# Kernel tuning notes

Hardware: AMD Instinct MI355X
Metric: run time of the kernel (lower is better)

## Reference

```python
"""One inference step (DEPTH layers) of a hybrid decoder with Hymba-style parallel head groups.

Each layer:
  adaLN(c) -> shift/scale/gate for two sub-layers
  h = RMSNorm(x)*(1+scale1)+shift1
  one combined input projection h @ w_in -> columns split into
     stick-breaking attention group (8 heads x 64): q, k, v   (QK-norm on q, k)
     HGRN2 group (8 heads, key/expand dim 64, value dim 64): q, f, i, g
  stick-breaking attention (strictly causal, no softmax, no positions), beta = sigmoid(q.k/sqrt(d) + b_head)
  HGRN2 gated linear recurrence S_t = diag(f_t) S_{t-1} + (1-f_t) i_t^T, o_t = S_t^T q_t,
     per-head gated RMSNorm with silu(g)
  concat group outputs -> one output projection -> x += gate1 * .
  squared-ReLU MLP on RMSNorm(x)*(1+scale2)+shift2 -> x += gate2 * .

Inputs:
  x_prompt (BATCH, SEQ, D_MODEL), x_sample (DEC_BATCH, DEC_SEQ, D_MODEL)
  cache_k, cache_v (DEPTH, N_PHYS_PAGES, PAGE_SIZE, 8, 64)  paged stick-breaking K (post QK-norm) / V
  state_hgrn (DEPTH, DEC_BATCH, 8, 64, 64)                 HGRN2 recurrent matrix state
  page_table (DEC_BATCH, PAST_LEN // PAGE_SIZE) int32
  c_prompt (BATCH, D_MODEL), c_sample (DEC_BATCH, D_MODEL)
  weights (see setup_inputs)
Output tuple:
  (y_prompt (BATCH, SEQ, D_MODEL),
   y_sample (DEC_BATCH, DEC_SEQ, D_MODEL),
   k_prompt (DEPTH, BATCH, SEQ, 8, 64), v_prompt (DEPTH, BATCH, SEQ, 8, 64),
   k_sample (DEPTH, DEC_BATCH, DEC_SEQ, 8, 64), v_sample (DEPTH, DEC_BATCH, DEC_SEQ, 8, 64),
   state_hgrn_prompt (DEPTH, BATCH, 8, 64, 64), state_hgrn_sample (DEPTH, DEC_BATCH, 8, 64, 64))
"""
import math
import jax, jax.numpy as jnp
from jax import lax

D_MODEL = 1024
BATCH = 8
SEQ = 2048
DEPTH = 1
DEC_BATCH = 128
DEC_SEQ = 4
PAST_LEN = 2048
PAGE_SIZE = 128

N_HEADS_SB = 8
HEAD_DIM = 64
SB_WIDTH = N_HEADS_SB * HEAD_DIM
SB_SCALE = HEAD_DIM ** -0.5
SB_BIAS_INIT = -8.0
Q_BLOCK = 128
N_HEADS_HG = 8
HG_KEY_DIM = 64
HG_VAL_DIM = 64
HG_QK = N_HEADS_HG * HG_KEY_DIM
HG_V = N_HEADS_HG * HG_VAL_DIM
HG_CHUNK = 64
MIX_WIDTH = SB_WIDTH + HG_V
N_IN = 3 * SB_WIDTH + 2 * HG_QK + 2 * HG_V
SPLITS = (SB_WIDTH, 2 * SB_WIDTH, 3 * SB_WIDTH, 3 * SB_WIDTH + HG_QK,
          3 * SB_WIDTH + 2 * HG_QK, 3 * SB_WIDTH + 2 * HG_QK + HG_V)
D_FF = 4 * D_MODEL
N_ADA = 6
EPS = 1e-6
F32 = jnp.float32


def rms_norm(x, g):
    xf = x.astype(F32)
    y = xf * lax.rsqrt(jnp.mean(xf * xf, axis=-1, keepdims=True) + EPS)
    return (y * g.astype(F32)).astype(x.dtype)


def stick_breaking(q, k, v, q_pos, bias):
    """q (B,Tq,H,D); k,v (B,Tk,H,D) at key positions 0..Tk-1; q_pos (Tq,) absolute; bias (H,).
    A[t,s] = beta[t,s] * prod_{s<j<t} (1-beta[t,j]), beta = sigmoid(q.k/sqrt(d) + bias), s<t."""
    z = jnp.einsum('bthd,bshd->bhts', q.astype(F32), k.astype(F32)) * SB_SCALE \
        + bias.astype(F32)[None, :, None, None]
    valid = jnp.arange(k.shape[1])[None, :] < q_pos[:, None]
    log_1m = jnp.where(valid, jax.nn.log_sigmoid(-z), 0.0)
    rev = lax.cumsum(log_1m, axis=3, reverse=True)
    tail = jnp.concatenate([rev[..., 1:], jnp.zeros_like(rev[..., :1])], axis=-1)
    w = jnp.where(valid, jnp.exp(jax.nn.log_sigmoid(z) + tail), 0.0)
    return jnp.einsum('bhts,bshd->bthd', w, v.astype(F32))


def hgrn2_chunked(q, k, v, log_f, s0):
    """Per-token causal recurrence S_t = diag(f_t) S_{t-1} + k_t v_t^T, o_t = S_t^T q_t,
    evaluated chunkwise. q,k,log_f (B,T,H,DK); v (B,T,H,DV); s0 (B,H,DK,DV)."""
    B, T, H, DK = q.shape
    C = math.gcd(T, HG_CHUNK)
    n = T // C
    rs = lambda a: a.reshape(B, n, C, H, a.shape[-1])
    q, k, v, g = rs(q), rs(k), rs(v), rs(log_f)
    b = jnp.cumsum(g, axis=2)
    b_last = b[:, :, -1:]
    q_dec = q * jnp.exp(b)
    k_dec = k * jnp.exp(-b)
    causal = jnp.tril(jnp.ones((C, C), dtype=bool))
    att = jnp.where(causal, jnp.einsum('bnthk,bnshk->bnhts', q_dec, k_dec), 0.0)
    o_intra = jnp.einsum('bnhts,bnshv->bnthv', att, v)
    d_state = jnp.einsum('bnshk,bnshv->bnhkv', k * jnp.exp(b_last - b), v)
    decay = jnp.exp(b_last[:, :, 0])

    def step(S, inp):
        dS, dec = inp
        return dec[..., None] * S + dS, S

    s_final, s_start = lax.scan(step, s0, (jnp.swapaxes(d_state, 0, 1), jnp.swapaxes(decay, 0, 1)))
    s_start = jnp.swapaxes(s_start, 0, 1)
    o_inter = jnp.einsum('bnthk,bnhkv->bnthv', q_dec, s_start)
    return (o_intra + o_inter).reshape(B, T, H, v.shape[-1]), s_final


def decoder_layer(x, c, w_ada, b_ada, n1, n2, w_in, qg, kg, sb_b, lb, hg_out_g, w_out, w_up, w_down,
                  k_past, v_past, s0):
    B, T, _ = x.shape
    ada = (jax.nn.silu(c) @ w_ada + b_ada)[:, None, :]
    sh1, sc1, g1, sh2, sc2, g2 = jnp.split(ada, N_ADA, axis=-1)
    h = rms_norm(x, n1) * (1 + sc1) + sh1
    proj = h @ w_in
    q_a, k_a, v_a, q_b, f_b, i_b, g_b = jnp.split(proj, SPLITS, axis=-1)
    q_a = rms_norm(q_a.reshape(B, T, N_HEADS_SB, HEAD_DIM), qg)
    k_a = rms_norm(k_a.reshape(B, T, N_HEADS_SB, HEAD_DIM), kg)
    v_a = v_a.reshape(B, T, N_HEADS_SB, HEAD_DIM)
    if k_past is None:
        nb = T // Q_BLOCK
        qb = jnp.swapaxes(q_a.reshape(B, nb, Q_BLOCK, N_HEADS_SB, HEAD_DIM), 0, 1)
        pos = jnp.arange(T).reshape(nb, Q_BLOCK)
        o_a = lax.map(lambda a: stick_breaking(a[0], k_a, v_a, a[1], sb_b), (qb, pos))
        o_a = jnp.swapaxes(o_a, 0, 1).reshape(B, T, SB_WIDTH)
    else:
        P = k_past.shape[1]
        k_all = jnp.concatenate([k_past.astype(k_a.dtype), k_a], axis=1)
        v_all = jnp.concatenate([v_past.astype(v_a.dtype), v_a], axis=1)
        o_a = stick_breaking(q_a, k_all, v_all, P + jnp.arange(T), sb_b).reshape(B, T, SB_WIDTH)
    f = lb + (1.0 - lb) * jax.nn.sigmoid(f_b.astype(F32))
    hq = jax.nn.silu(q_b.astype(F32)).reshape(B, T, N_HEADS_HG, HG_KEY_DIM)
    hk = (1.0 - f).reshape(B, T, N_HEADS_HG, HG_KEY_DIM)
    hlog_f = jnp.log(f).reshape(B, T, N_HEADS_HG, HG_KEY_DIM)
    hv = i_b.astype(F32).reshape(B, T, N_HEADS_HG, HG_VAL_DIM)
    o_b, s_new = hgrn2_chunked(hq, hk, hv, hlog_f, s0.astype(F32))
    o_b = rms_norm(o_b, hg_out_g) * jax.nn.silu(g_b.astype(F32)).reshape(B, T, N_HEADS_HG, HG_VAL_DIM)
    mix = jnp.concatenate([o_a.astype(x.dtype), o_b.reshape(B, T, HG_V).astype(x.dtype)], axis=-1) @ w_out
    x = x + g1 * mix
    h2 = rms_norm(x, n2) * (1 + sc2) + sh2
    x = x + g2 * (jnp.square(jax.nn.relu(h2 @ w_up)) @ w_down)
    return x, k_a, v_a, s_new.astype(x.dtype)


def setup_inputs(seed: int = 0) -> dict:
    key = jax.random.key(seed)
    ks = jax.random.split(key, 24)
    n_pages = PAST_LEN // PAGE_SIZE
    n_used = DEC_BATCH * n_pages
    n_phys = n_used + (n_used + 3) // 4
    nrm = lambda k, s, sc=1.0: jax.random.normal(k, s, F32) * sc
    perm = jax.random.permutation(ks[0], n_phys)
    page_table = perm[:n_used].reshape(DEC_BATCH, n_pages).astype(jnp.int32)
    return {
        "x_prompt": nrm(ks[1], (BATCH, SEQ, D_MODEL)),
        "x_sample": nrm(ks[2], (DEC_BATCH, DEC_SEQ, D_MODEL)),
        "cache_k": nrm(ks[3], (DEPTH, n_phys, PAGE_SIZE, N_HEADS_SB, HEAD_DIM)),
        "cache_v": nrm(ks[4], (DEPTH, n_phys, PAGE_SIZE, N_HEADS_SB, HEAD_DIM)),
        "state_hgrn": nrm(ks[5], (DEPTH, DEC_BATCH, N_HEADS_HG, HG_KEY_DIM, HG_VAL_DIM), 0.5),
        "page_table": page_table,
        "c_prompt": nrm(ks[6], (BATCH, D_MODEL)),
        "c_sample": nrm(ks[7], (DEC_BATCH, D_MODEL)),
        "w_ada": nrm(ks[8], (DEPTH, D_MODEL, N_ADA * D_MODEL), D_MODEL ** -0.5),
        "b_ada": nrm(ks[9], (DEPTH, N_ADA * D_MODEL), 0.02),
        "norm1_g": 1.0 + nrm(ks[10], (DEPTH, D_MODEL), 0.02),
        "norm2_g": 1.0 + nrm(ks[11], (DEPTH, D_MODEL), 0.02),
        "w_in": nrm(ks[12], (DEPTH, D_MODEL, N_IN), D_MODEL ** -0.5),
        "q_norm_g": 1.0 + nrm(ks[13], (DEPTH, HEAD_DIM), 0.02),
        "k_norm_g": 1.0 + nrm(ks[14], (DEPTH, HEAD_DIM), 0.02),
        "sb_bias": SB_BIAS_INIT + nrm(ks[20], (DEPTH, N_HEADS_SB), 0.1),
        "hg_lb_logits": nrm(ks[15], (DEPTH + 1, HG_QK), 0.1),
        "hg_out_g": 1.0 + nrm(ks[16], (DEPTH, HG_VAL_DIM), 0.02),
        "w_out": nrm(ks[17], (DEPTH, MIX_WIDTH, D_MODEL), MIX_WIDTH ** -0.5),
        "w_up": nrm(ks[18], (DEPTH, D_MODEL, D_FF), D_MODEL ** -0.5),
        "w_down": nrm(ks[19], (DEPTH, D_FF, D_MODEL), D_FF ** -0.5),
    }


def reference(x_prompt, x_sample, cache_k, cache_v, state_hgrn, page_table, c_prompt, c_sample,
              w_ada, b_ada, norm1_g, norm2_g, w_in, q_norm_g, k_norm_g, sb_bias, hg_lb_logits, hg_out_g,
              w_out, w_up, w_down):
    lb_sched = jnp.cumsum(jax.nn.softmax(hg_lb_logits.astype(F32), axis=0), axis=0)
    db = x_sample.shape[0]
    s0_prompt = jnp.zeros((x_prompt.shape[0], N_HEADS_HG, HG_KEY_DIM, HG_VAL_DIM), F32)
    y_p, y_s = x_prompt, x_sample
    kp, vp, ks_, vs_, sp, ss = [], [], [], [], [], []
    for l in range(DEPTH):
        lw = (w_ada[l], b_ada[l], norm1_g[l], norm2_g[l], w_in[l], q_norm_g[l], k_norm_g[l],
              sb_bias[l], lb_sched[l], hg_out_g[l], w_out[l], w_up[l], w_down[l])
        y_p, k_new, v_new, s_new = decoder_layer(y_p, c_prompt, *lw, None, None, s0_prompt)
        kp.append(k_new); vp.append(v_new); sp.append(s_new)
        k_past = cache_k[l][page_table].reshape(db, -1, N_HEADS_SB, HEAD_DIM)
        v_past = cache_v[l][page_table].reshape(db, -1, N_HEADS_SB, HEAD_DIM)
        y_s, k_new, v_new, s_new = decoder_layer(y_s, c_sample, *lw, k_past, v_past, state_hgrn[l])
        ks_.append(k_new); vs_.append(v_new); ss.append(s_new)
    return (y_p, y_s, jnp.stack(kp), jnp.stack(vp), jnp.stack(ks_), jnp.stack(vs_), jnp.stack(sp), jnp.stack(ss))
```

## Files before the change

### kernel.hip

```cpp
#include <hip/hip_runtime.h>
#include <cstdio>
#include <cstdint>
namespace cfg {
constexpr int DM = 1024, NP = 16384, NS = 512, MT = NP + NS, NIN = 3584, DFF = 4096, NADA = 6144, NADAROW = 136;
constexpr int SEQ = 2048, DB = 128, DSQ = 4, PAST = 2048, PAGE = 128, NPAGE = 16;
constexpr float EPS = 1e-6f;
constexpr float LOG2E = 1.4426950408889634f;
constexpr float QSCALE = 0.125f * LOG2E;
constexpr size_t O_Y = 0, O_KP = 17301504, O_VP = 25690112, O_KS = 34078720, O_VS = 34340864, O_SP = 34603008, O_SS = 34865152, O_END = 39059456;
}
namespace pg8 {
#define PG8_LAS __attribute__((address_space(3)))
typedef unsigned short bf16_t;
typedef short bf16x8 __attribute__((ext_vector_type(8)));
typedef float f32x4 __attribute__((ext_vector_type(4)));
typedef unsigned u32x4 __attribute__((ext_vector_type(4)));
constexpr int BM = 256, BK = 64, HALF = 128, HTB = HALF * BK * 2  , STAGE_BYTES = 8 * HTB, NXCD = 8, WGM = 8;

__host__ __device__ __forceinline__ int lds_byte(int r, int c) { const int st = (r >> 4) * 2 + (c >> 5), rr = r & 15, cc = c & 31, ob = rr * 64 + cc * 2; return st * 1024 + (ob ^ (((ob >> 9) & 1) << 5)); }
__host__ __device__ __forceinline__ void stage_rc(int b, int& R, int& C) { const int st = b / 1024, sb = b % 1024, swz = sb ^ (((sb >> 9) & 1) << 5); R = (st >> 1) * 16 + swz / 64; C = (st & 1) * 32 + (swz % 64) / 2; }
__host__ __device__ __forceinline__ int perm32(int rho) { const int n = rho >> 4, i = rho & 15; return 8 * (i >> 2) + 4 * n + (i & 3); }

struct Unit { int pm, pn; };
struct Gemm { const bf16_t* A; const bf16_t* Bt; int M, N, K; };

struct StaticOrder {
    int nM, nN, nwg, G, c;
    __host__ __device__ void init(int M, int N, int G_, int c_) { nM = M / BM; nN = N / BM; nwg = nM * nN; G = G_; c = c_; }
    __host__ __device__ bool next(int i, Unit& u) const {
        const long L = (long)i * G + c; if (L >= nwg) return false;
        int wgid = (int)L; { const int q = nwg / NXCD, r = nwg % NXCD, xcd = wgid % NXCD, off = wgid / NXCD; wgid = (xcd < r ? xcd * (q + 1) : r * (q + 1) + (xcd - r) * q) + off; }
        const int nig = WGM * nN, gid = wgid / nig, fm = gid * WGM, gsz = (nM - fm) < WGM ? (nM - fm) : WGM;
        u.pm = fm + ((wgid % nig) % gsz); u.pn = (wgid % nig) / gsz; return true;
    }
    __device__ __forceinline__ void a_ready(const Unit&) const {}
    __device__ __forceinline__ void done(const Unit&) const {}
};


__device__ __forceinline__ unsigned cvt_pk_bf16(float lo, float hi) { unsigned r; asm volatile("v_cvt_pk_bf16_f32 %0, %1, %2" : "=v"(r) : "v"(lo), "v"(hi)); return r; }
__device__ __forceinline__ float ex2(float x) { return __builtin_amdgcn_exp2f(x); }
__device__ __forceinline__ float rcpf_(float x) { return __builtin_amdgcn_rcpf(x); }
__device__ __forceinline__ float sigm(float x) { return rcpf_(1.0f + ex2(x * -1.4426950408889634f)); }
__device__ __forceinline__ u32x4 pack8(f32x4 a, f32x4 b) { u32x4 w; w.x = cvt_pk_bf16(a[0], a[1]); w.y = cvt_pk_bf16(a[2], a[3]); w.z = cvt_pk_bf16(b[0], b[1]); w.w = cvt_pk_bf16(b[2], b[3]); return w; }

struct EpiInProj {
    static constexpr bool PERM = true, AFTER_DRAIN = false;
    bf16_t *Qb, *Kb, *Vb, *HQ, *HV, *HG; float* LF; float* out; const float *qg, *kg, *lbl;
    __device__ __forceinline__ void operator()(const f32x4 (&acc)[2][2][4][2], const Unit& u, int wr, int wc, int fr, int fq) const {
        const int type = u.pn >> 1, head = (u.pn & 1) * 4 + wc;
        const int row0 = u.pm * BM + wr * 64 + fr;
        const int fcol = head * 64 + 8 * fq;
        const bool prompt = u.pm < cfg::NP / BM;
        if (type <= 1) {
            const float* g = type == 0 ? qg : kg;
            f32x4 gv[2][2];
#pragma unroll
// ... 229 lines not shown
#endif
constexpr int N_LAUNCHES = MK_N_LAUNCHES;
constexpr int NPHASE = 9;
using namespace cfg;

constexpr size_t MiB = 1u << 20;
constexpr size_t WS_CTL = 0, CTL_ZERO_BYTES = 1 * MiB;
constexpr size_t WS_WIN = 2 * MiB, WS_WOUT = 9 * MiB, WS_WUP = 11 * MiB, WS_WDN = 19 * MiB;
constexpr size_t WS_ADA = 27 * MiB;
constexpr size_t WS_DPO = 31 * MiB, WS_DPP = 34 * MiB;
constexpr size_t WS_H = 36 * MiB;
constexpr size_t WS_Q = 70 * MiB, WS_K = 87 * MiB, WS_V = 104 * MiB, WS_HQ = 121 * MiB, WS_HV = 138 * MiB, WS_HG = 155 * MiB;
constexpr size_t WS_LF = 172 * MiB;
constexpr size_t WS_MIX = 205 * MiB;
constexpr size_t WS_HUP = 240 * MiB, WS_END = 372 * MiB;
constexpr int CW_BAR = 4096, CW_Q = 8192;

constexpr int RING_OFF = 0, RING_BYTES = 131072;
constexpr int LDSCTL_OFF = RING_BYTES, MISC_OFF = LDSCTL_OFF + 320;
constexpr int LDS_BYTES = 147456;

#define GAS __attribute__((address_space(1)))
#define LAS __attribute__((address_space(3)))
typedef unsigned short bf16;
typedef unsigned v4u __attribute__((ext_vector_type(4)));
typedef unsigned v2u __attribute__((ext_vector_type(2)));
typedef float f32x4 __attribute__((ext_vector_type(4)));
typedef float f32x16 __attribute__((ext_vector_type(16)));
typedef short bf16x8 __attribute__((ext_vector_type(8)));
typedef short s16x4 __attribute__((ext_vector_type(4)));
typedef GAS unsigned gu32;
#define RLX_AGENT __ATOMIC_RELAXED, __HIP_MEMORY_SCOPE_AGENT
#define LDS_WAIT() asm volatile("s_waitcnt lgkmcnt(0)" ::: "memory")
#define VM_WAIT() asm volatile("s_waitcnt vmcnt(0)" ::: "memory")
__device__ __forceinline__ unsigned f2bf(float f) { unsigned u = __builtin_bit_cast(unsigned, f); return (u + 0x7fffu + ((u >> 16) & 1u)) >> 16; }
__device__ __forceinline__ unsigned pk2(float lo, float hi) { return pg8::cvt_pk_bf16(lo, hi); }
__device__ __forceinline__ float bf2f(unsigned short b) { return __builtin_bit_cast(float, (unsigned)b << 16); }
__device__ __forceinline__ float bflo(unsigned w) { return __builtin_bit_cast(float, w << 16); }
__device__ __forceinline__ float bfhi(unsigned w) { return __builtin_bit_cast(float, w & 0xffff0000u); }
using pg8::ex2; using pg8::rcpf_; using pg8::sigm;
__device__ __forceinline__ float wave_sum(float v) {
#pragma unroll
    for (int o = 1; o < 64; o <<= 1) v += __shfl_xor(v, o);
    return v;
}
__device__ __forceinline__ s16x4 vtr(const LAS unsigned char* p) { return __builtin_bit_cast(s16x4, __builtin_amdgcn_ds_read_tr16_b64_v4i16((LAS s16x4*)p)); }
__device__ __forceinline__ bf16x8 cat8(s16x4 a, s16x4 b) { return (bf16x8){a[0], a[1], a[2], a[3], b[0], b[1], b[2], b[3]}; }

#define XB_TMO      128
#define XB_XCNT(j)  (256  + 64 * (j))
#define XB_XSUB(j)  (1280 + 64 * (j))
#define XB_XGEN(j)  (2304 + 64 * (j))
#define XB_TOP      3328
#define XB_TOPGEN   3392
#define XCD_BAR_WORDS 3456
// ... 46 lines not shown
            const unsigned tg = og / nx;
            if (og + 1u == (tg + 1u) * nx) xb_add(&bar[XB_TOPGEN], 1u);
            else XB_SPIN(xb_ld(&bar[XB_TOPGEN]) == tg, bar);
            __builtin_amdgcn_fence(__ATOMIC_ACQUIRE, "agent");
            xb_add(&bar[XB_XGEN(b.x)], 1u);
            asm volatile("s_waitcnt vmcnt(0)" ::: "memory");
        } else {
            XB_SPIN(xb_ld(&bar[XB_XGEN(b.x)]) == gen, bar);
            __builtin_amdgcn_fence(__ATOMIC_ACQUIRE, "agent");
            asm volatile("s_waitcnt vmcnt(0)" ::: "memory");
        }
    }
    __syncthreads();
}

struct Args { const float* in[21]; float* out; unsigned char* ws; int ph_lo, ph_hi; };

__device__ __forceinline__ void p0_transpose_item(const float* W, int K, int N, bf16* WT, bool headperm, LAS float* scr, int item, int lane) {
    const int nblk = N / 32, kb = item / nblk, nb = item % nblk, k0 = 64 * kb, n0 = 32 * nb;
#pragma unroll 8
    for (int i = 0; i < 32; ++i) { const int kk = 2 * i + (lane >> 5); scr[kk * 33 + (lane & 31)] = W[(size_t)(k0 + kk) * N + n0 + (lane & 31)]; }
    LDS_WAIT(); asm volatile("" ::: "memory");
    int drow0 = n0;
    if (headperm) { const int g = (n0 & 255) >> 5; drow0 = (n0 & ~255) + 32 * (4 * (g & 1) + (g >> 1)); }
    const int c = lane & 7;
#pragma unroll
    for (int j = 0; j < 4; ++j) { const int n = (lane >> 3) + 8 * j; const LAS float* s = scr + (8 * c) * 33 + n;
        v4u o; o.x = pk2(s[0 * 33], s[1 * 33]); o.y = pk2(s[2 * 33], s[3 * 33]); o.z = pk2(s[4 * 33], s[5 * 33]); o.w = pk2(s[6 * 33], s[7 * 33]);
        *(GAS v4u*)(WT + (size_t)(drow0 + n) * K + k0 + 8 * c) = o; }
    LDS_WAIT(); asm volatile("" ::: "memory");
}
__device__ __forceinline__ float siluf(float x) { return x * sigm(x); }
__device__ __forceinline__ void p0_prologue(const Args& a, LAS unsigned char* lds, int tid, int lane, int wave, int bid, int G) {
    unsigned char* ws = a.ws;
    {
        LAS float* scr = (LAS float*)(lds + RING_OFF + wave * 16384);
        const int gw = bid * NWAVES + wave, NGW = G * NWAVES;
        constexpr int I_IN = (DM / 64) * (NIN / 32), I_OUT = (DM / 64) * (DM / 32), I_UP = (DM / 64) * (DFF / 32), I_DN = (DFF / 64) * (DM / 32);
        constexpr int NITEMS = I_IN + I_OUT + I_UP + I_DN;
        for (int it = gw; it < NITEMS; it += NGW) {
            int r = it;
            if (r < I_IN) { p0_transpose_item(a.in[12], DM, NIN, (bf16*)(ws + WS_WIN), true, scr, r, lane); continue; } r -= I_IN;
            if (r < I_OUT) { p0_transpose_item(a.in[18], DM, DM, (bf16*)(ws + WS_WOUT), false, scr, r, lane); continue; } r -= I_OUT;
            if (r < I_UP) { p0_transpose_item(a.in[19], DM, DFF, (bf16*)(ws + WS_WUP), false, scr, r, lane); continue; } r -= I_UP;
            p0_transpose_item(a.in[20], DFF, DM, (bf16*)(ws + WS_WDN), false, scr, r, lane);
        }
    }
    __syncthreads();
    {
        const float* w_ada = a.in[8]; const float* b_ada = a.in[9]; const float* c_p = a.in[6]; const float* c_s = a.in[7];
        float* ADA = (float*)(ws + WS_ADA);
        LAS bf16* Wt = (LAS bf16*)(lds + RING_OFF);
        constexpr int WST = 1032;
        for (int cb = bid; cb < NADA / 24; cb += G) {
            const int n0 = 24 * cb;
            for (int idx = tid; idx < 1024 * 6; idx += NWAVES * 64) { const int k = idx / 6, c4 = idx % 6;
                const f32x4 v = *(const f32x4*)(w_ada + (size_t)k * NADA + n0 + 4 * c4);
#pragma unroll
                for (int i = 0; i < 4; ++i) Wt[(4 * c4 + i) * WST + k] = (bf16)f2bf(v[i]); }
            for (int idx = tid; idx < 8 * 1024; idx += NWAVES * 64) Wt[(24 + (idx >> 10)) * WST + (idx & 1023)] = 0;
            __syncthreads();
// ... 40 lines not shown
        for (int j = 0; j < 4; ++j) s += (v[r][j].x * v[r][j].x + v[r][j].y * v[r][j].y) + (v[r][j].z * v[r][j].z + v[r][j].w * v[r][j].w);
        const float rstd = __builtin_amdgcn_rsqf(wave_sum(s) * (1.f / DM) + EPS);
        unsigned long long* o8 = (unsigned long long*)(H + (size_t)m * DM) + lane;
#pragma unroll
        for (int j = 0; j < 4; ++j) { const f32x4 y = v[r][j] * rstd * g[j] * (1.0f + sc[r][j]) + sh[r][j];
            o8[64 * j] = (unsigned long long)pk2(y.x, y.y) | ((unsigned long long)pk2(y.z, y.w) << 32); } }
}
__device__ __forceinline__ void norm_mod_phase(const float* src_p, const float* src_s, const float* ADA, int sh_off, int sc_off, const float* gain, bf16* H, int lane, int wave, int bid, int G) {
    const int gw = bid * NWAVES + wave, NGW = G * NWAVES;
    int m = gw;
    for (; m + 3 * NGW < MT; m += 4 * NGW) norm_mod_rows<4>(src_p, src_s, ADA, sh_off, sc_off, gain, H, lane, m, NGW);
    for (; m < MT; m += NGW) norm_mod_rows<1>(src_p, src_s, ADA, sh_off, sc_off, gain, H, lane, m, NGW);
}

constexpr int AT_KS = 144, AT_VS = 192;
constexpr int AT_K = 0, AT_V = 2 * 64 * AT_KS, AT_BYTES = AT_V + 2 * 64 * AT_VS;
__device__ __forceinline__ void attn_unit(const bf16* __restrict__ Qb, const bf16* __restrict__ Kb, const bf16* __restrict__ Vb, bf16* MIX, const float* sb_bias,
                                          LAS unsigned char* lds, int tid, int lane, int wave, int b, int h, int qb) {
    const int r32 = lane & 31, hi = lane >> 5, trel = 32 * wave + r32;
    const size_t mq = (size_t)b * SEQ + 256 * qb + trel;
    bf16x8 qr[4];
#pragma unroll
    for (int ds = 0; ds < 4; ++ds) qr[ds] = *(const bf16x8*)(Qb + mq * 512 + 64 * h + 16 * ds + 8 * hi);
    const float bias2 = sb_bias[h] * LOG2E;
    f32x16 o0, o1;
#pragma unroll
    for (int i = 0; i < 16; ++i) { o0[i] = 0.f; o1[i] = 0.f; }
    float R = 1.0f;
    const int NT = 4 * (qb + 1);
    const int skey = tid >> 3, sch = tid & 7;
    const bf16* kg = Kb + ((size_t)b * SEQ + skey) * 512 + 64 * h + 8 * sch;
    const bf16* vg = Vb + ((size_t)b * SEQ + skey) * 512 + 64 * h + 8 * sch;
    v4u kreg = *(const v4u*)(kg + (size_t)(NT - 1) * 64 * 512), vreg = *(const v4u*)(vg + (size_t)(NT - 1) * 64 * 512);
    const int kwr = skey * AT_KS + sch * 16, vwr = skey * AT_VS + sch * 16;
    const int krd = (32 * ((r32 >> 2) & 1) + (r32 & 3) + 4 * (r32 >> 3)) * AT_KS + 16 * hi;
    const int g16 = lane >> 4;
    const int vrd = (32 * (g16 >> 1) + ((lane & 15) >> 2)) * AT_VS + (16 * (g16 & 1) + 4 * (lane & 3)) * 2;
    int buf = 0;
    for (int jt = NT - 1; jt >= 0; --jt, buf ^= 1) {
        *(LAS v4u*)(lds + AT_K + buf * 64 * AT_KS + kwr) = kreg;
        *(LAS v4u*)(lds + AT_V + buf * 64 * AT_VS + vwr) = vreg;
        __syncthreads();
        if (jt > 0) { kreg = *(const v4u*)(kg + (size_t)(jt - 1) * 64 * 512); vreg = *(const v4u*)(vg + (size_t)(jt - 1) * 64 * 512); }
        const int jrel = jt - (NT - 4);
        if (jrel >= 0 && 2 * jrel > wave) continue;
        const LAS unsigned char* Kt = lds + AT_K + buf * 64 * AT_KS + krd;
        const LAS unsigned char* Vt = lds + AT_V + buf * 64 * AT_VS + vrd;
        f32x16 p0, p1;
#pragma unroll
        for (int i = 0; i < 16; ++i) { p0[i] = bias2; p1[i] = bias2; }
#pragma unroll
        for (int ds = 0; ds < 4; ++ds) {
            const bf16x8 a0 = *(const LAS bf16x8*)(Kt + 32 * ds), a1 = *(const LAS bf16x8*)(Kt + 16 * AT_KS + 32 * ds);
            p0 = __builtin_amdgcn_mfma_f32_32x32x16_bf16(a0, qr[ds], p0, 0, 0, 0);
            p1 = __builtin_amdgcn_mfma_f32_32x32x16_bf16(a1, qr[ds], p1, 0, 0, 0);
        }
        float e[32], r[32];
#pragma unroll
        for (int i = 0; i < 16; ++i) { e[i] = ex2(fminf(p0[i], 126.0f)); e[16 + i] = ex2(fminf(p1[i], 126.0f)); }
        if (jrel >= 0) {
            const int sb0 = 64 * jrel + 32 * hi;
#pragma unroll
            for (int i = 0; i < 32; ++i) e[i] = (sb0 + i < trel) ? e[i] : 0.0f;
        }
#pragma unroll
        for (int i = 0; i < 32; ++i) r[i] = rcpf_(1.0f + e[i]);
        float T;
        { float t8[8];
#pragma unroll
          for (int i = 0; i < 8; ++i) t8[i] = (r[4 * i] * r[4 * i + 1]) * (r[4 * i + 2] * r[4 * i + 3]);
          T = ((t8[0] * t8[1]) * (t8[2] * t8[3])) * ((t8[4] * t8[5]) * (t8[6] * t8[7])); }
        const float Tp = __shfl_xor(T, 32);
        float c = hi ? R : R * Tp;
#pragma unroll
        for (int i = 31; i >= 0; --i) { c *= r[i]; e[i] *= c; }
        R = R * T * Tp;
        bf16x8 pw[4];
#pragma unroll
        for (int j = 0; j < 4; ++j) { v4u w; w.x = pk2(e[8 * j], e[8 * j + 1]); w.y = pk2(e[8 * j + 2], e[8 * j + 3]); w.z = pk2(e[8 * j + 4], e[8 * j + 5]); w.w = pk2(e[8 * j + 6], e[8 * j + 7]); pw[j] = __builtin_bit_cast(bf16x8, w); }
#pragma unroll
        for (int j = 0; j < 4; ++j) {
            const bf16x8 v0 = cat8(vtr(Vt + j * 8 * AT_VS), vtr(Vt + j * 8 * AT_VS + 4 * AT_VS));
            const bf16x8 v1 = cat8(vtr(Vt + j * 8 * AT_VS + 64), vtr(Vt + j * 8 * AT_VS + 4 * AT_VS + 64));
            o0 = __builtin_amdgcn_mfma_f32_32x32x16_bf16(v0, pw[j], o0, 0, 0, 0);
            o1 = __builtin_amdgcn_mfma_f32_32x32x16_bf16(v1, pw[j], o1, 0, 0, 0);
        }
    }
    bf16* op = MIX + mq * DM + 64 * h + 4 * hi;
#pragma unroll
    for (int g4 = 0; g4 < 4; ++g4) {
        v2u w0, w1; w0.x = pk2(o0[4 * g4], o0[4 * g4 + 1]); w0.y = pk2(o0[4 * g4 + 2], o0[4 * g4 + 3]); w1.x = pk2(o1[4 * g4], o1[4 * g4 + 1]); w1.y = pk2(o1[4 * g4 + 2], o1[4 * g4 + 3]);
        *(v2u*)(op + 8 * g4) = w0; *(v2u*)(op + 32 + 8 * g4) = w1; }
    __syncthreads();
}

__device__ __forceinline__ float dec_qk(const f32x4 (&kv)[4], const f32x4 (&qv)[4], float bias2, bool newkeys, int lane, float& R) {
    float n4[4];
    const bool b0 = lane & 1, b1 = lane & 2, b2 = lane & 4, b3 = lane & 8;
#pragma unroll
    for (int i = 0; i < 4; ++i) {
        float v[4];
#pragma unroll
        for (int t = 0; t < 4; ++t) v[t] = (kv[i].x * qv[t].x + kv[i].y * qv[t].y) + (kv[i].z * qv[t].z + kv[i].w * qv[t].w);
        const float m0 = (b0 ? v[1] : v[0]) + __shfl_xor(b0 ? v[0] : v[1], 1), m1 = (b0 ? v[3] : v[2]) + __shfl_xor(b0 ? v[2] : v[3], 1);
        n4[i] = (b1 ? m1 : m0) + __shfl_xor(b1 ? m0 : m1, 2);
    }
    const float p0 = (b2 ? n4[1] : n4[0]) + __shfl_xor(b2 ? n4[0] : n4[1], 4), p1 = (b2 ? n4[3] : n4[2]) + __shfl_xor(b2 ? n4[2] : n4[3], 4);
    const float sc = (b3 ? p1 : p0) + __shfl_xor(b3 ? p0 : p1, 8);
    const int kappa = lane >> 2, t = lane & 3;
    float e = ex2(fminf(sc + bias2, 126.0f));
    if (newkeys) e = (kappa < t) ? e : 0.0f;
    const float r = rcpf_(1.0f + e);
    float x = r;
#pragma unroll
    for (int d = 4; d < 64; d <<= 1) { const float y = __shfl_down(x, d); x *= (lane + d < 64) ? y : 1.0f; }
    const float xs = __shfl_down(x, 4);
    const float excl = (lane + 4 < 64) ? xs : 1.0f;
    const float tot = __shfl(x, t);
    const float w = e * r * excl * R;
    R *= tot;
    return w;
}
__device__ __forceinline__ void dec_pv(const f32x4 (&vv)[4], float w, int lane, f32x4 (&o)[4]) {
#pragma unroll
    for (int i = 0; i < 4; ++i)
#pragma unroll
        for (int tt = 0; tt < 4; ++tt) { const float wb = __shfl(w, (lane & 48) + 4 * i + tt); o[tt] += wb * vv[i]; }
}
__device__ __forceinline__ void dec_hgrn_item(const Args& a, int item, int lane);
__device__ __forceinline__ void dec_seq_item(const Args& a, int sb, int lane, int wave) {
    const int h = wave, g = lane >> 4, c = lane & 15;
    const bf16* Qb = (const bf16*)(a.ws + WS_Q);
    const float* ck = a.in[2]; const float* cv = a.in[3]; const int* pt = (const int*)a.in[5] + sb * NPAGE;
    const float bias2 = a.in[15][h] * LOG2E;
    f32x4 qv[4];
#pragma unroll
    for (int t = 0; t < 4; ++t) { const v2u w = *(const v2u*)(Qb + (size_t)(NP + 4 * sb + t) * 512 + 64 * h + 4 * c); qv[t] = (f32x4){bflo(w.x), bfhi(w.x), bflo(w.y), bfhi(w.y)}; }
    f32x4 o[4];
#pragma unroll
    for (int t = 0; t < 4; ++t) o[t] = (f32x4){0.f, 0.f, 0.f, 0.f};
    float R = 1.0f;
    const size_t lane_off = (size_t)(4 * g) * 512 + 64 * h + 4 * c;
// ... 274 lines not shown
    volatile LAS unsigned* MISC = (volatile LAS unsigned*)(lds + MISC_OFF);
    const int tid0 = threadIdx.x;
    const int G = gridDim.x, bid = blockIdx.x;
    unsigned char* ws = args.ws;
    gu32* ctl = (gu32*)(ws + WS_CTL);
    for (int u = tid0; u < (LDS_BYTES - LDSCTL_OFF) / 4; u += NWAVES * 64) ((LAS unsigned*)(lds + LDSCTL_OFF))[u] = 0u;
    __syncthreads();
    XcdBarrier bar; bar.bar = (unsigned*)(ctl + CW_BAR); bar.x = 0; bar.st = nullptr;
    if (N_LAUNCHES == 1) bar = xcd_barrier_post((unsigned*)(ctl + CW_BAR), MISC + 8);
#define GRID_BAR() do { if (N_LAUNCHES == 1) xcd_barrier(bar); } while (0)
    const int lo = args.ph_lo, hi = args.ph_hi;
#define IN(k) (lo <= (k) && (k) < hi)
#define PHASE_IDS() int tid = tid0; asm volatile("" : "+v"(tid)); const int lane = tid & 63, wave = __builtin_amdgcn_readfirstlane(tid >> 6); (void)lane; (void)wave
    bf16* H = (bf16*)(ws + WS_H); float* ADA = (float*)(ws + WS_ADA); bf16* MIX = (bf16*)(ws + WS_MIX);

    if (IN(0)) { PHASE_IDS(); p0_prologue(args, lds, tid, lane, wave, bid, G); GRID_BAR(); }
    if (IN(1)) { PHASE_IDS(); norm_mod_phase(args.in[0], args.in[1], ADA, 0, 1024, args.in[10], H, lane, wave, bid, G); GRID_BAR(); }
    if (IN(2)) { PHASE_IDS();
        pg8::Gemm g{H, (const bf16*)(ws + WS_WIN), MT, NIN, DM}; pg8::StaticOrder S; S.init(MT, NIN, G, bid);
        pg8::EpiInProj E{(bf16*)(ws + WS_Q), (bf16*)(ws + WS_K), (bf16*)(ws + WS_V), (bf16*)(ws + WS_HQ), (bf16*)(ws + WS_HV), (bf16*)(ws + WS_HG), (float*)(ws + WS_LF), args.out, args.in[13], args.in[14], args.in[16]};
        pg8::gemm_phase<pg8::EpiInProj, pg8::StaticOrder, true, true>(lds + RING_OFF, g, S, E);
        GRID_BAR();
    }
    if (IN(3)) { PHASE_IDS();
#define POP(qi) ({ if (tid == 0) MISC[16] = __hip_atomic_fetch_add(ctl + CW_Q + 64 * (qi), 1u, RLX_AGENT); __syncthreads(); const int it_ = (int)MISC[16]; __syncthreads(); it_; })
#define LAUNDER() int tid_ = tid; asm volatile("" : "+v"(tid_)); const int lane_ = tid_ & 63, wave_ = __builtin_amdgcn_readfirstlane(tid_ >> 6)
        { LAUNDER(); for (;;) { const int it = POP(0); if (it >= 128) break; dec_seq_item(args, it, lane_, wave_); } }
        { LAUNDER(); for (;;) { const int it = POP(1); if (it >= 64) break; hgrn_chain(args, lds, tid_, lane_, wave_, it >> 3, it & 7); } }
        { LAUNDER(); for (;;) { const int u = POP(2); if (u >= 512) break; const int bh = u & 63;
            attn_unit((const bf16*)(ws + WS_Q), (const bf16*)(ws + WS_K), (const bf16*)(ws + WS_V), MIX, args.in[15], lds, tid_, lane_, wave_, bh >> 3, bh & 7, 7 - (u >> 6)); } }
#undef LAUNDER
#undef POP
        GRID_BAR();
    }
    if (IN(4)) { }
    if (IN(5)) { PHASE_IDS();
        { SkEpiResGate Es{args.in[1], args.out + (size_t)NP * DM, ADA, 2048};
          skinny_gemm<1, 4, SkEpiResGate>(MIX + (size_t)NP * DM, (const bf16*)(ws + WS_WOUT), DM, DM, Es, lds, tid, lane, wave, bid, G); }
        pg8::Gemm g{MIX, (const bf16*)(ws + WS_WOUT), NP, DM, DM}; pg8::StaticOrder S; S.init(NP, DM, G, bid);
        pg8::EpiResGate E{args.in[0], args.in[1], args.out, ADA, 2048};
        pg8::gemm_phase<pg8::EpiResGate, pg8::StaticOrder, true, true>(lds + RING_OFF, g, S, E);
        GRID_BAR();
// ... 44 lines not shown
```

Measured before the change: 873.7 us.

## Split grid into prompt-GEMM and sample-decode groups; pipeline attention and DPP reductions

The in-projection phase now splits the grid. Half the workgroups run the prompt GEMM. The other half run the sample GEMM, then immediately start the decode attention, or run the deferred weight transposes. Counter-based signals replace the global barrier between phases 2 and 3. The stick-breaking attention loop is software-pipelined with a triple-buffered V tile, two-group staggered staging and deferred PV MFMAs, and the suffix-product scan is restructured around permlane32_swap. The decode QK/PV reductions replace shuffles with DPP ops. These changes aim to overlap independent work and cut barrier and shuffle latency, at the cost of added spin-wait synchronization risk and more register pressure.

```diff
diff --git a/kernel.hip b/kernel.hip
--- a/kernel.hip
+++ b/kernel.hip
@@ -38,9 +38,17 @@
 };
 
 
+struct SampleOrder {
+    int d, nd;
+    __device__ __forceinline__ bool next(int i, Unit& u) const { const int j = d + i * nd; if (j >= 2 * (cfg::NIN / BM)) return false; u.pm = cfg::NP / BM + j / (cfg::NIN / BM); u.pn = j % (cfg::NIN / BM); return true; }
+    __device__ __forceinline__ void a_ready(const Unit&) const {}
+    __device__ __forceinline__ void done(const Unit&) const {}
+};
+
 __device__ __forceinline__ unsigned cvt_pk_bf16(float lo, float hi) { unsigned r; asm volatile("v_cvt_pk_bf16_f32 %0, %1, %2" : "=v"(r) : "v"(lo), "v"(hi)); return r; }
 __device__ __forceinline__ float ex2(float x) { return __builtin_amdgcn_exp2f(x); }
 __device__ __forceinline__ float rcpf_(float x) { return __builtin_amdgcn_rcpf(x); }
+__device__ __forceinline__ float minraw(float x, float c) { float r; asm("v_min_f32 %0, %1, %2" : "=v"(r) : "v"(x), "v"(c)); return r; }
 __device__ __forceinline__ float sigm(float x) { return rcpf_(1.0f + ex2(x * -1.4426950408889634f)); }
 __device__ __forceinline__ u32x4 pack8(f32x4 a, f32x4 b) { u32x4 w; w.x = cvt_pk_bf16(a[0], a[1]); w.y = cvt_pk_bf16(a[2], a[3]); w.z = cvt_pk_bf16(b[0], b[1]); w.w = cvt_pk_bf16(b[2], b[3]); return w; }
 
@@ -300,7 +308,7 @@
 constexpr size_t WS_LF = 172 * MiB;
 constexpr size_t WS_MIX = 205 * MiB;
 constexpr size_t WS_HUP = 240 * MiB, WS_END = 372 * MiB;
-constexpr int CW_BAR = 4096, CW_Q = 8192;
+constexpr int CW_TMO = 0, CW_BAR = 4096, CW_Q = 8192, CW_SAMPLE = 9216, CW_P2DONE = 9280;
 
 constexpr int RING_OFF = 0, RING_BYTES = 131072;
 constexpr int LDSCTL_OFF = RING_BYTES, MISC_OFF = LDSCTL_OFF + 320;
@@ -324,7 +332,7 @@
 __device__ __forceinline__ float bf2f(unsigned short b) { return __builtin_bit_cast(float, (unsigned)b << 16); }
 __device__ __forceinline__ float bflo(unsigned w) { return __builtin_bit_cast(float, w << 16); }
 __device__ __forceinline__ float bfhi(unsigned w) { return __builtin_bit_cast(float, w & 0xffff0000u); }
-using pg8::ex2; using pg8::rcpf_; using pg8::sigm;
+using pg8::ex2; using pg8::rcpf_; using pg8::sigm; using pg8::minraw;
 __device__ __forceinline__ float wave_sum(float v) {
 #pragma unroll
     for (int o = 1; o < 64; o <<= 1) v += __shfl_xor(v, o);
@@ -401,6 +409,20 @@
     __syncthreads();
 }
 
+__device__ __forceinline__ void wg_signal(gu32* cnt) {
+    asm volatile("s_waitcnt vmcnt(0)" ::: "memory");
+    __syncthreads();
+    if (threadIdx.x == 0) { __builtin_amdgcn_fence(__ATOMIC_RELEASE, "agent"); asm volatile("s_waitcnt vmcnt(0)" ::: "memory"); (void)__hip_atomic_fetch_add(cnt, 1u, RLX_AGENT); }
+}
+__device__ __forceinline__ void wg_wait_ge(gu32* cnt, unsigned n, gu32* tmo) {
+    if (threadIdx.x == 0) {
+        unsigned sp = 0;
+        while (__hip_atomic_load(cnt, RLX_AGENT) < n) { __builtin_amdgcn_s_sleep(4); if ((++sp & 1023u) == 0u) { if (__hip_atomic_load(tmo, RLX_AGENT) != 0u) break; if (sp > (1u << 22)) { __hip_atomic_store(tmo, 1u, RLX_AGENT); break; } } }
+        __builtin_amdgcn_fence(__ATOMIC_ACQUIRE, "agent"); asm volatile("s_waitcnt vmcnt(0)" ::: "memory");
+    }
+    __syncthreads();
+}
+
 struct Args { const float* in[21]; float* out; unsigned char* ws; int ph_lo, ph_hi; };
 
 __device__ __forceinline__ void p0_transpose_item(const float* W, int K, int N, bf16* WT, bool headperm, LAS float* scr, int item, int lane) {
@@ -418,20 +440,24 @@
     LDS_WAIT(); asm volatile("" ::: "memory");
 }
 __device__ __forceinline__ float siluf(float x) { return x * sigm(x); }
-__device__ __forceinline__ void p0_prologue(const Args& a, LAS unsigned char* lds, int tid, int lane, int wave, int bid, int G) {
+__device__ __forceinline__ void p0_transpose_rest(const Args& a, LAS unsigned char* lds, int lane, int gw, int ngw) {
+    LAS float* scr = (LAS float*)(lds + RING_OFF + (gw % NWAVES) * 16384);
+    constexpr int I_OUT = (DM / 64) * (DM / 32), I_UP = (DM / 64) * (DFF / 32), I_DN = (DFF / 64) * (DM / 32);
+    for (int it = gw; it < I_OUT + I_UP + I_DN; it += ngw) {
+        int r = it;
+        if (r < I_OUT) { p0_transpose_item(a.in[18], DM, DM, (bf16*)(a.ws + WS_WOUT), false, scr, r, lane); continue; } r -= I_OUT;
+        if (r < I_UP) { p0_transpose_item(a.in[19], DM, DFF, (bf16*)(a.ws + WS_WUP), false, scr, r, lane); continue; } r -= I_UP;
+        p0_transpose_item(a.in[20], DFF, DM, (bf16*)(a.ws + WS_WDN), false, scr, r, lane);
+    }
+}
+__device__ __forceinline__ void p0_prologue(const Args& a, LAS unsigned char* lds, int tid, int lane, int wave, int bid, int G, bool defer_rest) {
     unsigned char* ws = a.ws;
     {
         LAS float* scr = (LAS float*)(lds + RING_OFF + wave * 16384);
         const int gw = bid * NWAVES + wave, NGW = G * NWAVES;
-        constexpr int I_IN = (DM / 64) * (NIN / 32), I_OUT = (DM / 64) * (DM / 32), I_UP = (DM / 64) * (DFF / 32), I_DN = (DFF / 64) * (DM / 32);
-        constexpr int NITEMS = I_IN + I_OUT + I_UP + I_DN;
-        for (int it = gw; it < NITEMS; it += NGW) {
-            int r = it;
-            if (r < I_IN) { p0_transpose_item(a.in[12], DM, NIN, (bf16*)(ws + WS_WIN), true, scr, r, lane); continue; } r -= I_IN;
-            if (r < I_OUT) { p0_transpose_item(a.in[18], DM, DM, (bf16*)(ws + WS_WOUT), false, scr, r, lane); continue; } r -= I_OUT;
-            if (r < I_UP) { p0_transpose_item(a.in[19], DM, DFF, (bf16*)(ws + WS_WUP), false, scr, r, lane); continue; } r -= I_UP;
-            p0_transpose_item(a.in[20], DFF, DM, (bf16*)(ws + WS_WDN), false, scr, r, lane);
-        }
+        constexpr int I_IN = (DM / 64) * (NIN / 32);
+        for (int it = gw; it < I_IN; it += NGW) p0_transpose_item(a.in[12], DM, NIN, (bf16*)(ws + WS_WIN), true, scr, it, lane);
+        if (!defer_rest) p0_transpose_rest(a, lds, lane, gw, NGW);
     }
     __syncthreads();
     {
@@ -502,52 +528,69 @@
 }
 
 constexpr int AT_KS = 144, AT_VS = 192;
-constexpr int AT_K = 0, AT_V = 2 * 64 * AT_KS, AT_BYTES = AT_V + 2 * 64 * AT_VS;
+constexpr int AT_K = 0, AT_V = 2 * 64 * AT_KS, AT_BYTES = AT_V + 3 * 64 * AT_VS;
 __device__ __forceinline__ void attn_unit(const bf16* __restrict__ Qb, const bf16* __restrict__ Kb, const bf16* __restrict__ Vb, bf16* MIX, const float* sb_bias,
                                           LAS unsigned char* lds, int tid, int lane, int wave, int b, int h, int qb) {
-    const int r32 = lane & 31, hi = lane >> 5, trel = 32 * wave + r32;
+#define AT_BAR() do { asm volatile("s_waitcnt lgkmcnt(0)" ::: "memory"); __builtin_amdgcn_s_barrier(); asm volatile("" ::: "memory"); } while (0)
+    const int r32 = lane & 31, hi = lane >> 5, trel = 32 * wave + r32, grp = wave >> 2;
     const size_t mq = (size_t)b * SEQ + 256 * qb + trel;
     bf16x8 qr[4];
 #pragma unroll
     for (int ds = 0; ds < 4; ++ds) qr[ds] = *(const bf16x8*)(Qb + mq * 512 + 64 * h + 16 * ds + 8 * hi);
     const float bias2 = sb_bias[h] * LOG2E;
-    f32x16 o0, o1;
-#pragma unroll
-    for (int i = 0; i < 16; ++i) { o0[i] = 0.f; o1[i] = 0.f; }
+    f32x16 o0, o1, p0, p1;
+#pragma unroll
+    for (int i = 0; i < 16; ++i) { o0[i] = 0.f; o1[i] = 0.f; p0[i] = 0.f; p1[i] = 0.f; }
+    bf16x8 pw[4];
+#pragma unroll
+    for (int j = 0; j < 4; ++j) pw[j] = (bf16x8){0, 0, 0, 0, 0, 0, 0, 0};
     float R = 1.0f;
     const int NT = 4 * (qb + 1);
     const int skey = tid >> 3, sch = tid & 7;
     const bf16* kg = Kb + ((size_t)b * SEQ + skey) * 512 + 64 * h + 8 * sch;
     const bf16* vg = Vb + ((size_t)b * SEQ + skey) * 512 + 64 * h + 8 * sch;
-    v4u kreg = *(const v4u*)(kg + (size_t)(NT - 1) * 64 * 512), vreg = *(const v4u*)(vg + (size_t)(NT - 1) * 64 * 512);
+#define AT_GOFF(t) ((size_t)(NT - 1 - ((t) < NT ? (t) : NT - 1)) * 64 * 512)
+    v4u kA = *(const v4u*)(kg + AT_GOFF(0)), vA = *(const v4u*)(vg + AT_GOFF(0)), kB = *(const v4u*)(kg + AT_GOFF(1)), vB = *(const v4u*)(vg + AT_GOFF(1));
     const int kwr = skey * AT_KS + sch * 16, vwr = skey * AT_VS + sch * 16;
     const int krd = (32 * ((r32 >> 2) & 1) + (r32 & 3) + 4 * (r32 >> 3)) * AT_KS + 16 * hi;
     const int g16 = lane >> 4;
     const int vrd = (32 * (g16 >> 1) + ((lane & 15) >> 2)) * AT_VS + (16 * (g16 & 1) + 4 * (lane & 3)) * 2;
-    int buf = 0;
-    for (int jt = NT - 1; jt >= 0; --jt, buf ^= 1) {
-        *(LAS v4u*)(lds + AT_K + buf * 64 * AT_KS + kwr) = kreg;
-        *(LAS v4u*)(lds + AT_V + buf * 64 * AT_VS + vwr) = vreg;
-        __syncthreads();
-        if (jt > 0) { kreg = *(const v4u*)(kg + (size_t)(jt - 1) * 64 * 512); vreg = *(const v4u*)(vg + (size_t)(jt - 1) * 64 * 512); }
-        const int jrel = jt - (NT - 4);
-        if (jrel >= 0 && 2 * jrel > wave) continue;
-        const LAS unsigned char* Kt = lds + AT_K + buf * 64 * AT_KS + krd;
-        const LAS unsigned char* Vt = lds + AT_V + buf * 64 * AT_VS + vrd;
-        f32x16 p0, p1;
-#pragma unroll
-        for (int i = 0; i < 16; ++i) { p0[i] = bias2; p1[i] = bias2; }
-#pragma unroll
-        for (int ds = 0; ds < 4; ++ds) {
-            const bf16x8 a0 = *(const LAS bf16x8*)(Kt + 32 * ds), a1 = *(const LAS bf16x8*)(Kt + 16 * AT_KS + 32 * ds);
-            p0 = __builtin_amdgcn_mfma_f32_32x32x16_bf16(a0, qr[ds], p0, 0, 0, 0);
-            p1 = __builtin_amdgcn_mfma_f32_32x32x16_bf16(a1, qr[ds], p1, 0, 0, 0);
+#define AT_SKIP(t) ((t) < 4 && 2 * (3 - (t)) > wave)
+    auto stage = [&](const int t, v4u& KR, v4u& VR) __attribute__((always_inline)) {
+        *(LAS v4u*)(lds + AT_K + (t & 1) * 64 * AT_KS + kwr) = KR;
+        *(LAS v4u*)(lds + AT_V + (t % 3) * 64 * AT_VS + vwr) = VR;
+        KR = *(const v4u*)(kg + AT_GOFF(t + 2)); VR = *(const v4u*)(vg + AT_GOFF(t + 2));
+    };
+    auto segA = [&](const int t) __attribute__((always_inline)) {
+        if (t >= 1 && !AT_SKIP(t - 1)) {
+            const LAS unsigned char* Vt = lds + AT_V + ((t - 1) % 3) * 64 * AT_VS + vrd;
+#pragma unroll
+            for (int j = 0; j < 4; ++j) {
+                const bf16x8 v0 = cat8(vtr(Vt + j * 8 * AT_VS), vtr(Vt + j * 8 * AT_VS + 4 * AT_VS));
+                const bf16x8 v1 = cat8(vtr(Vt + j * 8 * AT_VS + 64), vtr(Vt + j * 8 * AT_VS + 4 * AT_VS + 64));
+                o0 = __builtin_amdgcn_mfma_f32_32x32x16_bf16(v0, pw[j], o0, 0, 0, 0);
+                o1 = __builtin_amdgcn_mfma_f32_32x32x16_bf16(v1, pw[j], o1, 0, 0, 0);
+            }
         }
+        if (t < NT && !AT_SKIP(t)) {
+            const LAS unsigned char* Kt = lds + AT_K + (t & 1) * 64 * AT_KS + krd;
+#pragma unroll
+            for (int i = 0; i < 16; ++i) { p0[i] = bias2; p1[i] = bias2; }
+#pragma unroll
+            for (int ds = 0; ds < 4; ++ds) {
+                const bf16x8 a0 = *(const LAS bf16x8*)(Kt + 32 * ds), a1 = *(const LAS bf16x8*)(Kt + 16 * AT_KS + 32 * ds);
+                p0 = __builtin_amdgcn_mfma_f32_32x32x16_bf16(a0, qr[ds], p0, 0, 0, 0);
+                p1 = __builtin_amdgcn_mfma_f32_32x32x16_bf16(a1, qr[ds], p1, 0, 0, 0);
+            }
+        }
+    };
+    auto segB = [&](const int t) __attribute__((always_inline)) {
+        if (t >= NT || AT_SKIP(t)) return;
         float e[32], r[32];
 #pragma unroll
-        for (int i = 0; i < 16; ++i) { e[i] = ex2(fminf(p0[i], 126.0f)); e[16 + i] = ex2(fminf(p1[i], 126.0f)); }
-        if (jrel >= 0) {
-            const int sb0 = 64 * jrel + 32 * hi;
+        for (int i = 0; i < 16; ++i) { e[i] = ex2(minraw(p0[i], 126.0f)); e[16 + i] = ex2(minraw(p1[i], 126.0f)); }
+        if (t < 4) {
+            const int sb0 = 64 * (3 - t) + 32 * hi;
 #pragma unroll
             for (int i = 0; i < 32; ++i) e[i] = (sb0 + i < trel) ? e[i] : 0.0f;
         }
@@ -558,62 +601,84 @@
 #pragma unroll
           for (int i = 0; i < 8; ++i) t8[i] = (r[4 * i] * r[4 * i + 1]) * (r[4 * i + 2] * r[4 * i + 3]);
           T = ((t8[0] * t8[1]) * (t8[2] * t8[3])) * ((t8[4] * t8[5]) * (t8[6] * t8[7])); }
-        const float Tp = __shfl_xor(T, 32);
-        float c = hi ? R : R * Tp;
-#pragma unroll
-        for (int i = 31; i >= 0; --i) { c *= r[i]; e[i] *= c; }
-        R = R * T * Tp;
-        bf16x8 pw[4];
+        const auto rr = __builtin_amdgcn_permlane32_swap(__float_as_uint(T), __float_as_uint(T), false, false);
+        const float Tlo = __uint_as_float(rr[0]), Thi = __uint_as_float(rr[1]);
+        float ca = hi ? R : R * Thi;
+        float cb = 1.0f;
+#pragma unroll
+        for (int i = 15; i >= 0; --i) { ca *= r[16 + i]; e[16 + i] *= ca; cb *= r[i]; e[i] *= cb; }
+#pragma unroll
+        for (int i = 0; i < 16; ++i) e[i] *= ca;
+        R = R * Tlo * Thi;
 #pragma unroll
         for (int j = 0; j < 4; ++j) { v4u w; w.x = pk2(e[8 * j], e[8 * j + 1]); w.y = pk2(e[8 * j + 2], e[8 * j + 3]); w.z = pk2(e[8 * j + 4], e[8 * j + 5]); w.w = pk2(e[8 * j + 6], e[8 * j + 7]); pw[j] = __builtin_bit_cast(bf16x8, w); }
-#pragma unroll
-        for (int j = 0; j < 4; ++j) {
-            const bf16x8 v0 = cat8(vtr(Vt + j * 8 * AT_VS), vtr(Vt + j * 8 * AT_VS + 4 * AT_VS));
-            const bf16x8 v1 = cat8(vtr(Vt + j * 8 * AT_VS + 64), vtr(Vt + j * 8 * AT_VS + 4 * AT_VS + 64));
-            o0 = __builtin_amdgcn_mfma_f32_32x32x16_bf16(v0, pw[j], o0, 0, 0, 0);
-            o1 = __builtin_amdgcn_mfma_f32_32x32x16_bf16(v1, pw[j], o1, 0, 0, 0);
-        }
-    }
+    };
+    auto iter = [&](const int t, v4u& KN, v4u& VN) __attribute__((always_inline)) {
+        AT_BAR();
+        if (grp == 1 && t + 1 < NT) stage(t + 1, KN, VN);
+        segA(t);
+        AT_BAR();
+        if (grp == 0 && t + 1 < NT) stage(t + 1, KN, VN);
+        segB(t);
+    };
+    stage(0, kA, vA);
+    if (grp == 1) AT_BAR();
+    for (int t = 0; t < NT; t += 2) { iter(t, kB, vB); iter(t + 1, kA, vA); }
+    AT_BAR();
+    segA(NT);
+    if (grp == 0) AT_BAR();
+#undef AT_SKIP
+#undef AT_GOFF
     bf16* op = MIX + mq * DM + 64 * h + 4 * hi;
 #pragma unroll
     for (int g4 = 0; g4 < 4; ++g4) {
         v2u w0, w1; w0.x = pk2(o0[4 * g4], o0[4 * g4 + 1]); w0.y = pk2(o0[4 * g4 + 2], o0[4 * g4 + 3]); w1.x = pk2(o1[4 * g4], o1[4 * g4 + 1]); w1.y = pk2(o1[4 * g4 + 2], o1[4 * g4 + 3]);
         *(v2u*)(op + 8 * g4) = w0; *(v2u*)(op + 32 + 8 * g4) = w1; }
-    __syncthreads();
-}
-
+    AT_BAR();
+#undef AT_BAR
+}
+
+template <int CTRL> __device__ __forceinline__ float dppf(float x) { return __builtin_bit_cast(float, __builtin_amdgcn_update_dpp(0, __builtin_bit_cast(int, x), CTRL, 0xf, 0xf, true)); }
+template <int CTRL> __device__ __forceinline__ float dppo(float o, float x) { return __builtin_bit_cast(float, __builtin_amdgcn_update_dpp(__builtin_bit_cast(int, o), __builtin_bit_cast(int, x), CTRL, 0xf, 0xf, false)); }
 __device__ __forceinline__ float dec_qk(const f32x4 (&kv)[4], const f32x4 (&qv)[4], float bias2, bool newkeys, int lane, float& R) {
-    float n4[4];
-    const bool b0 = lane & 1, b1 = lane & 2, b2 = lane & 4, b3 = lane & 8;
-#pragma unroll
-    for (int i = 0; i < 4; ++i) {
-        float v[4];
-#pragma unroll
-        for (int t = 0; t < 4; ++t) v[t] = (kv[i].x * qv[t].x + kv[i].y * qv[t].y) + (kv[i].z * qv[t].z + kv[i].w * qv[t].w);
-        const float m0 = (b0 ? v[1] : v[0]) + __shfl_xor(b0 ? v[0] : v[1], 1), m1 = (b0 ? v[3] : v[2]) + __shfl_xor(b0 ? v[2] : v[3], 1);
-        n4[i] = (b1 ? m1 : m0) + __shfl_xor(b1 ? m0 : m1, 2);
-    }
-    const float p0 = (b2 ? n4[1] : n4[0]) + __shfl_xor(b2 ? n4[0] : n4[1], 4), p1 = (b2 ? n4[3] : n4[2]) + __shfl_xor(b2 ? n4[2] : n4[3], 4);
-    const float sc = (b3 ? p1 : p0) + __shfl_xor(b3 ? p0 : p1, 8);
-    const int kappa = lane >> 2, t = lane & 3;
-    float e = ex2(fminf(sc + bias2, 126.0f));
+    const bool c0 = lane & 1, c1 = lane & 2, c2 = lane & 4, c3 = lane & 8;
+    float a8[8];
+#pragma unroll
+    for (int ip = 0; ip < 2; ++ip) {
+        float lo[4], hi[4];
+#pragma unroll
+        for (int t = 0; t < 4; ++t) { const f32x4 k0 = kv[2 * ip], k1 = kv[2 * ip + 1], q = qv[t];
+            lo[t] = __builtin_fmaf(k0.w, q.w, __builtin_fmaf(k0.z, q.z, __builtin_fmaf(k0.y, q.y, k0.x * q.x)));
+            hi[t] = __builtin_fmaf(k1.w, q.w, __builtin_fmaf(k1.z, q.z, __builtin_fmaf(k1.y, q.y, k1.x * q.x))); }
+#pragma unroll
+        for (int t = 0; t < 4; ++t) a8[4 * ip + t] = (c2 ? hi[t] : lo[t]) + dppf<0x141>(c2 ? lo[t] : hi[t]);
+    }
+    float b4[4];
+#pragma unroll
+    for (int j = 0; j < 4; ++j) b4[j] = (c0 ? a8[2 * j + 1] : a8[2 * j]) + dppf<0xB1>(c0 ? a8[2 * j] : a8[2 * j + 1]);
+    float d2[2];
+#pragma unroll
+    for (int j = 0; j < 2; ++j) d2[j] = (c1 ? b4[2 * j + 1] : b4[2 * j]) + dppf<0x4E>(c1 ? b4[2 * j] : b4[2 * j + 1]);
+    const float sc = (c3 ? d2[1] : d2[0]) + dppf<0x128>(c3 ? d2[0] : d2[1]);
+    const int kappa = lane >> 2, t = lane & 3, g = lane >> 4;
+    float e = ex2(minraw(sc + bias2, 126.0f));
     if (newkeys) e = (kappa < t) ? e : 0.0f;
     const float r = rcpf_(1.0f + e);
     float x = r;
-#pragma unroll
-    for (int d = 4; d < 64; d <<= 1) { const float y = __shfl_down(x, d); x *= (lane + d < 64) ? y : 1.0f; }
-    const float xs = __shfl_down(x, 4);
-    const float excl = (lane + 4 < 64) ? xs : 1.0f;
-    const float tot = __shfl(x, t);
-    const float w = e * r * excl * R;
-    R *= tot;
+    x *= dppo<0x104>(1.0f, x);
+    x *= dppo<0x108>(1.0f, x);
+    const float xe = dppo<0x104>(1.0f, x);
+    const float t0 = __shfl(x, t), t1 = __shfl(x, 16 + t), t2 = __shfl(x, 32 + t), t3 = __shfl(x, 48 + t);
+    const float pc = (g < 1 ? t1 : 1.0f) * (g < 2 ? t2 : 1.0f) * (g < 3 ? t3 : 1.0f);
+    const float w = (e * r) * (xe * pc) * R;
+    R *= (t0 * t1) * (t2 * t3);
     return w;
 }
 __device__ __forceinline__ void dec_pv(const f32x4 (&vv)[4], float w, int lane, f32x4 (&o)[4]) {
-#pragma unroll
-    for (int i = 0; i < 4; ++i)
-#pragma unroll
-        for (int tt = 0; tt < 4; ++tt) { const float wb = __shfl(w, (lane & 48) + 4 * i + tt); o[tt] += wb * vv[i]; }
+#define PVB(i, tt) o[tt] += dppf<0x150 + 4 * (i) + (tt)>(w) * vv[i]
+    PVB(0, 0); PVB(0, 1); PVB(0, 2); PVB(0, 3); PVB(1, 0); PVB(1, 1); PVB(1, 2); PVB(1, 3);
+    PVB(2, 0); PVB(2, 1); PVB(2, 2); PVB(2, 3); PVB(3, 0); PVB(3, 1); PVB(3, 2); PVB(3, 3);
+#undef PVB
 }
 __device__ __forceinline__ void dec_hgrn_item(const Args& a, int item, int lane);
 __device__ __forceinline__ void dec_seq_item(const Args& a, int sb, int lane, int wave) {
@@ -918,18 +983,23 @@
 #define PHASE_IDS() int tid = tid0; asm volatile("" : "+v"(tid)); const int lane = tid & 63, wave = __builtin_amdgcn_readfirstlane(tid >> 6); (void)lane; (void)wave
     bf16* H = (bf16*)(ws + WS_H); float* ADA = (float*)(ws + WS_ADA); bf16* MIX = (bf16*)(ws + WS_MIX);
 
-    if (IN(0)) { PHASE_IDS(); p0_prologue(args, lds, tid, lane, wave, bid, G); GRID_BAR(); }
+    const bool defer_rest = (G - G / 2) > 28 && lo == 0 && hi > 2;
+    if (IN(0)) { PHASE_IDS(); p0_prologue(args, lds, tid, lane, wave, bid, G, defer_rest); GRID_BAR(); }
     if (IN(1)) { PHASE_IDS(); norm_mod_phase(args.in[0], args.in[1], ADA, 0, 1024, args.in[10], H, lane, wave, bid, G); GRID_BAR(); }
+    const int NGW = G / 2, NDW = G - NGW, dwg = bid - NGW;
+    const unsigned n_samp = NDW < 28 ? NDW : 28;
     if (IN(2)) { PHASE_IDS();
-        pg8::Gemm g{H, (const bf16*)(ws + WS_WIN), MT, NIN, DM}; pg8::StaticOrder S; S.init(MT, NIN, G, bid);
+        pg8::Gemm g{H, (const bf16*)(ws + WS_WIN), MT, NIN, DM};
         pg8::EpiInProj E{(bf16*)(ws + WS_Q), (bf16*)(ws + WS_K), (bf16*)(ws + WS_V), (bf16*)(ws + WS_HQ), (bf16*)(ws + WS_HV), (bf16*)(ws + WS_HG), (float*)(ws + WS_LF), args.out, args.in[13], args.in[14], args.in[16]};
-        pg8::gemm_phase<pg8::EpiInProj, pg8::StaticOrder, true, true>(lds + RING_OFF, g, S, E);
-        GRID_BAR();
+        if (bid < NGW) { pg8::StaticOrder S; S.init(NP, NIN, NGW, bid); pg8::gemm_phase<pg8::EpiInProj, pg8::StaticOrder, true, true>(lds + RING_OFF, g, S, E); wg_signal(ctl + CW_P2DONE); }
+        else if (dwg < 28) { pg8::SampleOrder S{dwg, NDW}; pg8::gemm_phase<pg8::EpiInProj, pg8::SampleOrder, true, true>(lds + RING_OFF, g, S, E); wg_signal(ctl + CW_SAMPLE); }
+        else if (defer_rest) p0_transpose_rest(args, lds, lane, (dwg - 28) * NWAVES + wave, (NDW - 28) * NWAVES);
     }
     if (IN(3)) { PHASE_IDS();
 #define POP(qi) ({ if (tid == 0) MISC[16] = __hip_atomic_fetch_add(ctl + CW_Q + 64 * (qi), 1u, RLX_AGENT); __syncthreads(); const int it_ = (int)MISC[16]; __syncthreads(); it_; })
 #define LAUNDER() int tid_ = tid; asm volatile("" : "+v"(tid_)); const int lane_ = tid_ & 63, wave_ = __builtin_amdgcn_readfirstlane(tid_ >> 6)
-        { LAUNDER(); for (;;) { const int it = POP(0); if (it >= 128) break; dec_seq_item(args, it, lane_, wave_); } }
+        if (bid >= NGW) { LAUNDER(); wg_wait_ge(ctl + CW_SAMPLE, n_samp, ctl + CW_TMO); for (int it = dwg; it < DB; it += NDW) dec_seq_item(args, it, lane_, wave_); }
+        wg_wait_ge(ctl + CW_P2DONE, (unsigned)NGW, ctl + CW_TMO);
         { LAUNDER(); for (;;) { const int it = POP(1); if (it >= 64) break; hgrn_chain(args, lds, tid_, lane_, wave_, it >> 3, it & 7); } }
         { LAUNDER(); for (;;) { const int u = POP(2); if (u >= 512) break; const int bh = u & 63;
             attn_unit((const bf16*)(ws + WS_Q), (const bf16*)(ws + WS_K), (const bf16*)(ws + WS_V), MIX, args.in[15], lds, tid_, lane_, wave_, bh >> 3, bh & 7, 7 - (u >> 6)); } }
```

After: 829.1 us. -5.1%, faster.
